# Performance work log

Hardware: AMD Instinct MI355X
Metric: run time of the kernel (lower is better)

## Reference

```python
"""Two-layer hybrid streaming-encoder trunk (chunk-causal, CHUNK = 64 frames).

Layer 0 (even): one combined input projection feeds two parallel head groups,
  A = differential attention (4 heads, two softmax maps each, learned lambda, ALiBi,
      block-causal chunk mask, swept in 128-query blocks) and
  B = chunked band attention (8 heads, own chunk + previous 8 chunks, learned
      clipped relative-position bias);
  outputs are concatenated into one output projection.
Layer 1 (odd): one combined input projection feeds
  C = multi-scale retention (4 heads, chunkwise-recurrent form, swish gate, group norm) and
  D = chunked spatial-gating token MLP (4 channel groups, 128x128 lower-triangular mixing);
  outputs concatenated into one output projection.
Every layer: x <- LN(alpha*x + mixer(x)); x <- LN(alpha*x + SwiGLU(x))  (DeepNorm post-norm).

Input  x: (BATCH, SEQ, D_MODEL) float32.  Output: (BATCH, SEQ, D_MODEL).
"""
import math
import jax, jax.numpy as jnp
from jax import lax

D_MODEL = 1024
BATCH = 4
SEQ = 8192
DEPTH = 2

CHUNK = 64
Q_BLOCK = 128
HEAD_DIM = 64
A_HEADS = 4
A_VDIM = 2 * HEAD_DIM
B_HEADS = 8
B_LEFT_CHUNKS = 8
REL_CLIP = 128
C_HEADS = 4
C_QK_DIM = 64
C_V_DIM = 128
D_CHUNK = 128
D_GROUPS = 4
D_WIDTH = 512
D_FF = -(-(8 * D_MODEL) // (3 * 256)) * 256

A_W = A_HEADS * A_VDIM
B_W = B_HEADS * HEAD_DIM
C_W = C_HEADS * C_V_DIM
C_QK_W = C_HEADS * C_QK_DIM
IN_EVEN = 3 * A_W + 3 * B_W
IN_ODD = 2 * C_QK_W + 2 * C_W + 2 * D_WIDTH
MIX_EVEN = A_W + B_W
MIX_ODD = C_W + D_WIDTH
N_EVEN = (DEPTH + 1) // 2
N_ODD = DEPTH // 2
ALPHA = (2.0 * DEPTH) ** 0.25
BETA = (8.0 * DEPTH) ** -0.25
LN_EPS = 1e-5
NEG_INF = -1e30


def layer_norm(x, g, b):
    xf = x.astype(jnp.float32)
    mu = jnp.mean(xf, -1, keepdims=True)
    var = jnp.mean(jnp.square(xf - mu), -1, keepdims=True)
    return ((xf - mu) * lax.rsqrt(var + LN_EPS)).astype(x.dtype) * g + b


def rms_norm(x, g):
    xf = x.astype(jnp.float32)
    return (xf * lax.rsqrt(jnp.mean(xf * xf, -1, keepdims=True) + LN_EPS)).astype(x.dtype) * g


def group_norm_heads(x, g, b):
    xf = x.astype(jnp.float32)
    mu = jnp.mean(xf, -1, keepdims=True)
    var = jnp.mean(jnp.square(xf - mu), -1, keepdims=True)
    y = ((xf - mu) * lax.rsqrt(var + LN_EPS)).astype(x.dtype)
    return y.reshape(x.shape[0], x.shape[1], -1) * g + b


def alibi_slopes(n_heads):
    return 2.0 ** (-8.0 * jnp.arange(1, n_heads + 1, dtype=jnp.float32) / n_heads)


def diff_attention(q, k, v, lam, lam_init, subln_g):
    bsz, seq, h, _, d = q.shape
    nb = seq // Q_BLOCK
    kpos = jnp.arange(seq)
    slopes = alibi_slopes(h)
    scale = d ** -0.5

    def one_block(args):
        qb, i = args
        tq = i * Q_BLOCK + jnp.arange(Q_BLOCK)
        s = jnp.einsum('bqhmd,bkhmd->bhmqk', qb, k).astype(jnp.float32) * scale
        dist = jnp.abs(tq[:, None] - kpos[None, :]).astype(jnp.float32)
        allowed = (kpos[None, :] // CHUNK) <= (tq[:, None] // CHUNK)
        bias = jnp.where(allowed[None], -slopes[:, None, None] * dist[None], NEG_INF)
        p = jax.nn.softmax(s + bias[None, :, None], axis=-1)
        w = (p[:, :, 0] - lam * p[:, :, 1]).astype(v.dtype)
        return jnp.einsum('bhqk,bkhe->bqhe', w, v)

    qbs = q.reshape(bsz, nb, Q_BLOCK, h, 2, d).swapaxes(0, 1)
    o = lax.map(one_block, (qbs, jnp.arange(nb)))
    o = o.swapaxes(0, 1).reshape(bsz, seq, h, 2 * d)
    o = rms_norm(o, subln_g) * (1.0 - lam_init)
    return o.reshape(bsz, seq, h * 2 * d)


def band_attention(q, k, v, rel_bias):
    bsz, seq, h, d = q.shape
    nc = seq // CHUNK
    nband = B_LEFT_CHUNKS + 1
    pad = B_LEFT_CHUNKS * CHUNK
    band = nband * CHUNK
    rel = pad + jnp.arange(CHUNK)[:, None] - jnp.arange(band)[None, :]
    bias = rel_bias.astype(jnp.float32)[:, jnp.clip(rel, -REL_CLIP, REL_CLIP) + REL_CLIP]
    key_pos = (jnp.arange(nc)[:, None] - B_LEFT_CHUNKS) * CHUNK + jnp.arange(band)[None, :]
    valid = key_pos >= 0
    scale = d ** -0.5

    def one_seq(args):
        qs, ks, vs = args
        qc = qs.reshape(nc, CHUNK, h, d)
        kp = jnp.pad(ks, ((pad, 0), (0, 0), (0, 0))).reshape(nc + B_LEFT_CHUNKS, CHUNK, h, d)
        vp = jnp.pad(vs, ((pad, 0), (0, 0), (0, 0))).reshape(nc + B_LEFT_CHUNKS, CHUNK, h, d)
        kb = jnp.concatenate([kp[j:j + nc] for j in range(nband)], axis=1)
        vb = jnp.concatenate([vp[j:j + nc] for j in range(nband)], axis=1)
        s = jnp.einsum('cqhd,ckhd->hcqk', qc, kb).astype(jnp.float32) * scale + bias[:, None]
        s = jnp.where(valid[None, :, None, :], s, NEG_INF)
        p = jax.nn.softmax(s, axis=-1).astype(vs.dtype)
        return jnp.einsum('hcqk,ckhd->cqhd', p, vb).reshape(seq, h * d)

    return lax.map(one_seq, (q, k, v))


def retention(q, k, v):
    bsz, seq, h, dk = q.shape
    dv = v.shape[-1]
    nc = seq // CHUNK
    log_gamma = jnp.log(1.0 - 2.0 ** (-5.0 - jnp.arange(h, dtype=jnp.float32)))
    idx = jnp.arange(CHUNK, dtype=jnp.float32)
    diff = idx[:, None] - idx[None, :]
    decay_mask = jnp.where(diff >= 0, jnp.exp(log_gamma[:, None, None] * jnp.maximum(diff, 0.0)), 0.0)
    q_decay = jnp.exp(log_gamma[:, None] * (idx + 1.0))
    k_decay = jnp.exp(log_gamma[:, None] * (CHUNK - 1.0 - idx))
    chunk_decay = jnp.exp(log_gamma * CHUNK)

    def to_chunks(t):
        return t.astype(jnp.float32).reshape(bsz, nc, CHUNK, h, t.shape[-1]).transpose(1, 0, 3, 2, 4)

    qc, kc, vc = to_chunks(q), to_chunks(k * dk ** -0.5), to_chunks(v)
    scores = jnp.einsum('cbhld,cbhmd->cbhlm', qc, kc) * decay_mask
    inner = jnp.einsum('cbhlm,cbhme->cbhle', scores, vc)
    kv = jnp.einsum('cbhmd,hm,cbhme->cbhde', kc, k_decay, vc)

    def step(state, kv_c):
        return chunk_decay[None, :, None, None] * state + kv_c, state

    _, prev = lax.scan(step, jnp.zeros((bsz, h, dk, dv), jnp.float32), kv)
    cross = jnp.einsum('cbhld,cbhde->cbhle', qc, prev) * q_decay[:, :, None]
    o = (inner + cross).transpose(1, 0, 3, 2, 4).reshape(bsz, seq, h, dv)
    return o.astype(q.dtype)


def spatial_gating(z, w_s, b_s, ln_g, ln_b):
    bsz, seq, _ = z.shape
    u, v = jnp.split(z, 2, axis=-1)
    v = layer_norm(v, ln_g, ln_b)
    gw = D_WIDTH // D_GROUPS
    vc = v.reshape(bsz, seq // D_CHUNK, D_CHUNK, D_GROUPS, gw)
    causal = jnp.tril(jnp.ones((D_CHUNK, D_CHUNK), dtype=bool))
    ws = jnp.where(causal[None], w_s, 0)
    mixed = jnp.einsum('gts,bnsgc->bntgc', ws, vc) + b_s.T[:, :, None]
    return u * mixed.reshape(bsz, seq, D_WIDTH)


def swiglu(x, w_gate, w_up, w_down):
    return (jax.nn.silu(x @ w_gate) * (x @ w_up)) @ w_down


def setup_inputs(seed: int = 0) -> dict:
    key = jax.random.key(seed)
    ks = jax.random.split(key, 26)
    f32 = jnp.float32

    def nrm(k, shape, std):
        return jax.random.normal(k, shape, f32) * std

    ne, no = N_EVEN, N_ODD
    return {
        'x': nrm(ks[0], (BATCH, SEQ, D_MODEL), 1.0),
        'w_in_even': nrm(ks[1], (ne, D_MODEL, IN_EVEN), D_MODEL ** -0.5),
        'lam_q1': nrm(ks[2], (ne, HEAD_DIM), 0.1),
        'lam_k1': nrm(ks[3], (ne, HEAD_DIM), 0.1),
        'lam_q2': nrm(ks[4], (ne, HEAD_DIM), 0.1),
        'lam_k2': nrm(ks[5], (ne, HEAD_DIM), 0.1),
        'diff_subln_g': 1.0 + nrm(ks[6], (ne, A_VDIM), 0.02),
        'rel_bias': nrm(ks[7], (ne, B_HEADS, 2 * REL_CLIP + 1), 0.1),
        'w_out_even': nrm(ks[8], (ne, MIX_EVEN, D_MODEL), BETA * MIX_EVEN ** -0.5),
        'w_in_odd': nrm(ks[9], (no, D_MODEL, IN_ODD), D_MODEL ** -0.5),
        'ret_gn_g': 1.0 + nrm(ks[10], (no, C_W), 0.02),
        'ret_gn_b': nrm(ks[11], (no, C_W), 0.02),
        'sgu_ln_g': 1.0 + nrm(ks[12], (no, D_WIDTH), 0.02),
        'sgu_ln_b': nrm(ks[13], (no, D_WIDTH), 0.02),
        'sgu_w': nrm(ks[14], (no, D_GROUPS, D_CHUNK, D_CHUNK), D_CHUNK ** -0.5),
        'sgu_b': 1.0 + nrm(ks[15], (no, D_GROUPS, D_CHUNK), 0.02),
        'w_out_odd': nrm(ks[16], (no, MIX_ODD, D_MODEL), BETA * MIX_ODD ** -0.5),
        'ln_mix_g': 1.0 + nrm(ks[17], (DEPTH, D_MODEL), 0.02),
        'ln_mix_b': nrm(ks[18], (DEPTH, D_MODEL), 0.02),
        'ffn_w_gate': nrm(ks[19], (DEPTH, D_MODEL, D_FF), D_MODEL ** -0.5),
        'ffn_w_up': nrm(ks[20], (DEPTH, D_MODEL, D_FF), D_MODEL ** -0.5),
        'ffn_w_down': nrm(ks[21], (DEPTH, D_FF, D_MODEL), BETA * D_FF ** -0.5),
        'ln_ffn_g': 1.0 + nrm(ks[22], (DEPTH, D_MODEL), 0.02),
        'ln_ffn_b': nrm(ks[23], (DEPTH, D_MODEL), 0.02),
    }


def reference(x, w_in_even, lam_q1, lam_k1, lam_q2, lam_k2, diff_subln_g, rel_bias, w_out_even,
              w_in_odd, ret_gn_g, ret_gn_b, sgu_ln_g, sgu_ln_b, sgu_w, sgu_b, w_out_odd,
              ln_mix_g, ln_mix_b, ffn_w_gate, ffn_w_up, ffn_w_down, ln_ffn_g, ln_ffn_b):
    bsz, seq, _ = x.shape
    for l in range(DEPTH):
        j = l // 2
        if l % 2 == 0:
            hproj = x @ w_in_even[j]
            qa, ka, va, qb, kb, vb = jnp.split(
                hproj, [A_W, 2 * A_W, 3 * A_W, 3 * A_W + B_W, 3 * A_W + 2 * B_W], axis=-1)
            lam_init = 0.8 - 0.6 * math.exp(-0.3 * l)
            lam = (jnp.exp(jnp.sum(lam_q1[j].astype(jnp.float32) * lam_k1[j].astype(jnp.float32)))
                   - jnp.exp(jnp.sum(lam_q2[j].astype(jnp.float32) * lam_k2[j].astype(jnp.float32)))
                   + lam_init)
            o_a = diff_attention(qa.reshape(bsz, seq, A_HEADS, 2, HEAD_DIM),
                                 ka.reshape(bsz, seq, A_HEADS, 2, HEAD_DIM),
                                 va.reshape(bsz, seq, A_HEADS, A_VDIM),
                                 lam, lam_init, diff_subln_g[j])
            o_b = band_attention(qb.reshape(bsz, seq, B_HEADS, HEAD_DIM),
                                 kb.reshape(bsz, seq, B_HEADS, HEAD_DIM),
                                 vb.reshape(bsz, seq, B_HEADS, HEAD_DIM),
                                 rel_bias[j])
            mix = jnp.concatenate([o_a, o_b], axis=-1) @ w_out_even[j]
        else:
            hproj = x @ w_in_odd[j]
            qc, kc, vc, gc, zd = jnp.split(
                hproj, [C_QK_W, 2 * C_QK_W, 2 * C_QK_W + C_W, 2 * C_QK_W + 2 * C_W], axis=-1)
            o_c = retention(qc.reshape(bsz, seq, C_HEADS, C_QK_DIM),
                            kc.reshape(bsz, seq, C_HEADS, C_QK_DIM),
                            vc.reshape(bsz, seq, C_HEADS, C_V_DIM))
            o_c = group_norm_heads(o_c, ret_gn_g[j], ret_gn_b[j]) * jax.nn.silu(gc)
            o_d = spatial_gating(jax.nn.gelu(zd), sgu_w[j], sgu_b[j], sgu_ln_g[j], sgu_ln_b[j])
            mix = jnp.concatenate([o_c, o_d], axis=-1) @ w_out_odd[j]
        x = layer_norm(ALPHA * x + mix, ln_mix_g[l], ln_mix_b[l])
        x = layer_norm(ALPHA * x + swiglu(x, ffn_w_gate[l], ffn_w_up[l], ffn_w_down[l]),
                       ln_ffn_g[l], ln_ffn_b[l])
    return x
```

## Files before the change

### kernel.hip

```cpp
#include <hip/hip_runtime.h>
#include <cstdio>
#include <cstdint>

typedef unsigned short bf16_t;
#define DEV __device__ __forceinline__

constexpr int BATCH = 4, SEQ = 8192, DM = 1024, MTOK = BATCH * SEQ;
constexpr int IN_EVEN = 3072, IN_ODD = 2560, DFF = 2816;
constexpr float ALPHA = 1.4142135623730951f, LN_EPS = 1e-5f;

constexpr size_t MiB = 1u << 20;
constexpr size_t WS_CTL = 0;
constexpr size_t WS_WINE = 1 * MiB;
constexpr size_t WS_WOUTE = 7 * MiB;
constexpr size_t WS_WINO = 9 * MiB;
constexpr size_t WS_WOUTO = 14 * MiB;
constexpr size_t WS_WGU0 = 16 * MiB;
constexpr size_t WS_WDN0 = 27 * MiB;
constexpr size_t WS_WGU1 = 33 * MiB;
constexpr size_t WS_WDN1 = 44 * MiB;
constexpr size_t WS_SGUW = 50 * MiB;
constexpr size_t WS_KN2 = 50 * MiB + 512 * 1024;
constexpr size_t WS_XB = 52 * MiB;
constexpr size_t WS_HP = 116 * MiB;
// ... 347 lines not shown
#pragma unroll
                for (int m = 0; m < 4; ++m)
#pragma unroll
                    for (int n = 0; n < 2; ++n) acc[a][b][m][n] = (f32x4){0.f, 0.f, 0.f, 0.f};
        cur = nxt; cA = nA; cB = nB; ++ui;
        if constexpr (ALIGN_EPI) { if (wr == 1) PG8_BAR; }
    }
    PG8_WAIT_V(0);
    if constexpr (!ALIGN_EPI) { if (wr == 0) PG8_BAR; }
    PG8_BAR;
    if constexpr (Epi::AFTER_DRAIN) { E.fused(acc, cur, wr, wc, fr, fq, lds, wid, lane); S.done(cur); }
#undef PG8_SA
#undef PG8_SB
#undef PG8_STAGE
#undef PG8_LDA
#undef PG8_LDB
#undef PG8_MMA
#undef PG8_WAIT_V
#undef PG8_WAIT_L
#undef PG8_BAR
#undef PG8_SCHED
}
}
#define LAS __attribute__((address_space(3)))
typedef float f32x4 __attribute__((ext_vector_type(4)));
typedef unsigned u32x4 __attribute__((ext_vector_type(4)));
typedef unsigned u32x2 __attribute__((ext_vector_type(2)));
constexpr int NWAVES = 8, NTHR = 512;
constexpr int LDS_BYTES = 147456;
constexpr int NPHASE = 17;
#ifndef PROBE_DUP
#define PROBE_DUP 0u
#endif

struct Args { const float* in[24]; float* out; unsigned char* ws; int ph_lo, ph_hi; };
typedef const __attribute__((address_space(4))) unsigned char* kptr_t;
DEV const float* kin(kptr_t kp, int k) { return *(const float* const __attribute__((address_space(4)))*)(kp + 8 * k); }
DEV float* kout(kptr_t kp) { return *(float* const __attribute__((address_space(4)))*)(kp + 192); }
DEV unsigned char* kws(kptr_t kp) { return *(unsigned char* const __attribute__((address_space(4)))*)(kp + 200); }
static_assert(sizeof(Args) == 216, "Args layout");

DEV float wave_sum(float v) {
#pragma unroll
    for (int o = 1; o < 64; o <<= 1) v += __shfl_xor(v, o);
    return v;
}
DEV unsigned pk2(float lo, float hi) { return pg8::cvt_pk_bf16(lo, hi); }

DEV void p0_transpose_item(const float* W, int K, int N, bf16_t* WT, int mode, LAS float* scr, int item, int lane) {
    const int nblk = N / 32, kb = item / nblk, nb = item % nblk, k0 = 64 * kb, n0 = 32 * nb;
#pragma unroll 8
    for (int i = 0; i < 32; ++i) { const int kk = 2 * i + (lane >> 5); scr[kk * 33 + (lane & 31)] = W[(size_t)(k0 + kk) * N + n0 + (lane & 31)]; }
    asm volatile("s_waitcnt lgkmcnt(0)" ::: "memory");
    const int c = lane & 7;
#pragma unroll
    for (int j = 0; j < 4; ++j) { const int nl = (lane >> 3) + 8 * j, n = n0 + nl; const LAS float* s = scr + (8 * c) * 33 + nl;
        const int r = mode == 0 ? n : (256 * (n >> 7) + (n & 127) + (mode == 2 ? 128 : 0));
        u32x4 o; o.x = pk2(s[0 * 33], s[1 * 33]); o.y = pk2(s[2 * 33], s[3 * 33]); o.z = pk2(s[4 * 33], s[5 * 33]); o.w = pk2(s[6 * 33], s[7 * 33]);
        *(u32x4*)(WT + (size_t)r * K + k0 + 8 * c) = o; }
    asm volatile("s_waitcnt lgkmcnt(0)" ::: "memory");
}
DEV void p0_prologue(kptr_t kp, LAS unsigned char* lds, int gw, int NGW, int wave, int lane) {
    LAS float* scr = (LAS float*)(lds + wave * 16384);
    unsigned char* ws = kws(kp);
    constexpr int I_INE = (DM / 64) * (IN_EVEN / 32), I_SQ = (DM / 64) * (DM / 32), I_INO = (DM / 64) * (IN_ODD / 32), I_GU = (DM / 64) * (DFF / 32), I_DN = (DFF / 64) * (DM / 32);
    constexpr int NITEMS = I_INE + 2 * I_SQ + I_INO + 4 * I_GU + 2 * I_DN;
// ... 9 lines not shown
        else if ((r -= I_GU) < I_GU) { W = kin(kp, 20) + (size_t)DM * DFF; K = DM; N = DFF; mode = 2; dst = (bf16_t*)(ws + WS_WGU1); }
        else if ((r -= I_GU) < I_DN) { W = kin(kp, 21); K = DFF; N = DM; dst = (bf16_t*)(ws + WS_WDN0); }
        else { r -= I_DN; W = kin(kp, 21) + (size_t)DM * DFF; K = DFF; N = DM; dst = (bf16_t*)(ws + WS_WDN1); }
        p0_transpose_item(W, K, N, dst, mode, scr, r, lane);
    }
    { bf16_t* wsb = (bf16_t*)(ws + WS_SGUW);
      for (int i = gw * 64 + lane; i < 4 * 128 * 128; i += NGW * 64) { const int t = (i >> 7) & 127, sx = i & 127; wsb[i] = sx <= t ? f2bf(kin(kp, 14)[i]) : (bf16_t)0; } }
    const f32x4* x4 = (const f32x4*)kin(kp, 0); u32x2* o2 = (u32x2*)(ws + WS_XB);
    for (size_t i = (size_t)gw * 64 + lane; i < (size_t)MTOK * DM / 4; i += (size_t)NGW * 64) { const f32x4 v = x4[i]; u32x2 w; w.x = pk2(v.x, v.y); w.y = pk2(v.z, v.w); o2[i] = w; }
}
DEV void ln_phase(const float* Y, const float* g, const float* b, float* XF, bf16_t* XB, int gw, int NGW, int lane) {
    f32x4 gv[4], bv[4];
#pragma unroll
    for (int j = 0; j < 4; ++j) { gv[j] = ((const f32x4*)g)[lane + 64 * j]; bv[j] = ((const f32x4*)b)[lane + 64 * j]; }
    for (int m = gw; m < MTOK; m += NGW) {
        const f32x4* xr = (const f32x4*)(Y + (size_t)m * DM) + lane;
        f32x4 v[4]; float s = 0.f;
#pragma unroll
        for (int j = 0; j < 4; ++j) { v[j] = xr[64 * j]; s += (v[j].x + v[j].y) + (v[j].z + v[j].w); }
        const float mean = wave_sum(s) * (1.f / DM); float s2 = 0.f;
#pragma unroll
        for (int j = 0; j < 4; ++j) { v[j] = v[j] - mean; s2 += (v[j].x * v[j].x + v[j].y * v[j].y) + (v[j].z * v[j].z + v[j].w * v[j].w); }
        const float rstd = rsqrtf(wave_sum(s2) * (1.f / DM) + LN_EPS);
        f32x4* of = (f32x4*)(XF + (size_t)m * DM) + lane; u32x2* ob = (u32x2*)(XB + (size_t)m * DM) + lane;
#pragma unroll
        for (int j = 0; j < 4; ++j) { const f32x4 o = v[j] * rstd * gv[j] + bv[j]; of[64 * j] = o; u32x2 w; w.x = pk2(o.x, o.y); w.y = pk2(o.z, o.w); ob[64 * j] = w; }
    }
}

namespace att {
typedef short bf16x8 __attribute__((ext_vector_type(8)));
typedef short s16x4 __attribute__((ext_vector_type(4)));
typedef float f32x16 __attribute__((ext_vector_type(16)));
constexpr int KROW = 272, VROW = 320;
constexpr int KT_BYTES = 64 * KROW, VT_BYTES = 64 * VROW, STAGE = KT_BYTES + VT_BYTES;
constexpr int LDS_WSF = 2 * STAGE;
constexpr int LDS_TAB = LDS_WSF + 8 * 256;
constexpr int LDS_PM = LDS_TAB + 2064;
constexpr int LDS_FLAG = LDS_PM + 1024;
constexpr int XROW = 132;
constexpr float LOG2E = 1.4426950408889634f, C1 = 0.125f * LOG2E;
constexpr float SKIP_T = 40.f;
DEV int crow(int reg, int hh) { return (reg & 3) + 8 * (reg >> 2) + 4 * hh; }
DEV s16x4 vtr(const LAS unsigned char* p) { typedef short v4i16_t __attribute__((ext_vector_type(4))); return __builtin_bit_cast(s16x4, __builtin_amdgcn_ds_read_tr16_b64_v4i16((LAS v4i16_t*)p)); }
#define ATT_SB() __builtin_amdgcn_sched_barrier(0)

DEV void knorm_phase(const bf16_t* __restrict__ HP, float* __restrict__ KN2, int gw, int NGW, int lane) {
    for (int t = gw; t < BATCH * 128; t += NGW) {
        float mx = 0.f;
        for (int st = 0; st < 8; ++st) { const u32x4* p = (const u32x4*)(HP + ((size_t)t * 64 + st * 8 + (lane >> 3)) * IN_EVEN + 512 + (lane & 7) * 64); float ss = 0.f;
#pragma unroll
            for (int j = 0; j < 8; ++j) { const u32x4 v = p[j]; const unsigned w[4] = {v.x, v.y, v.z, v.w};
#pragma unroll
                for (int q = 0; q < 4; ++q) { const float a = __uint_as_float(w[q] << 16), c = __uint_as_float(w[q] & 0xffff0000u); ss += a * a + c * c; } }
            mx = __builtin_fmaxf(mx, ss); }
        mx = __builtin_fmaxf(mx, __shfl_xor(mx, 8)); mx = __builtin_fmaxf(mx, __shfl_xor(mx, 16)); mx = __builtin_fmaxf(mx, __shfl_xor(mx, 32));
        if (lane < 8) KN2[(size_t)t * 8 + lane] = mx;
    }
}

template <int MODE> DEV void attn_unit(LAS unsigned char* lds, const bf16_t* __restrict__ HP, bf16_t* __restrict__ MC, int b, int hx, int qb, float lam, const float* __restrict__ subg, const float* __restrict__ relb, const float* __restrict__ KN2, int tid) {
    const int lane = tid & 63, wave = __builtin_amdgcn_readfirstlane(tid >> 6), g = wave >> 2, wq = wave & 3, r = lane & 31, hh = lane >> 5;
    constexpr int QOFF = MODE == 0 ? 0 : 1536, KOFF = MODE == 0 ? 512 : 2048, VOFF = MODE == 0 ? 1024 : 2560, NEB = MODE == 0 ? 4 : 2;
    const size_t row0 = (size_t)b * SEQ; const int q0 = qb * 128;
    const int cw = 2 * qb + (wq >> 1);
    const int kt_lo = MODE == 0 ? 0 : (2 * qb - 8 > 0 ? 2 * qb - 8 : 0), kt_hi = 2 * qb + 1;
    LAS float* wsf = (LAS float*)(lds + LDS_WSF) + wave * 64;
    LAS float* tab = (LAS float*)(lds + LDS_TAB);
    LAS float* PM = (LAS float*)(lds + LDS_PM);
    volatile LAS unsigned* flag = (volatile LAS unsigned*)(lds + LDS_FLAG);
    if (MODE == 1) { for (int i = tid; i < 514; i += NTHR) tab[i] = relb[(2 * hx + (i >= 257 ? 1 : 0)) * 257 + (i >= 257 ? i - 257 : i)] * LOG2E; }
    if (MODE == 0 && wq == 0) {
        float v0 = __builtin_sqrtf(KN2[((size_t)b * 128 + lane) * 8 + hx * 2 + g]), v1 = __builtin_sqrtf(KN2[((size_t)b * 128 + 64 + lane) * 8 + hx * 2 + g]);
#pragma unroll
        for (int o = 1; o < 64; o <<= 1) { const float t0 = __shfl_up(v0, o), t1 = __shfl_up(v1, o); if (lane >= o) { v0 = __builtin_fmaxf(v0, t0); v1 = __builtin_fmaxf(v1, t1); } }
        v1 = __builtin_fmaxf(v1, __shfl(v0, 63));
        PM[g * 128 + lane] = v0; PM[g * 128 + 64 + lane] = v1;
    }
    bf16x8 qf[4];
    { const bf16_t* qp = HP + (row0 + q0 + 32 * wq + r) * IN_EVEN + QOFF + hx * 128 + g * 64 + hh * 8;
#pragma unroll
      for (int ds = 0; ds < 4; ++ds) qf[ds] = *(const bf16x8*)(qp + 16 * ds); }
    float qn = 0.f;
    if (MODE == 0) { float ss = 0.f;
#pragma unroll
        for (int ds = 0; ds < 4; ++ds) { const u32x4 w4 = __builtin_bit_cast(u32x4, qf[ds]); const unsigned w[4] = {w4.x, w4.y, w4.z, w4.w};
#pragma unroll
            for (int q = 0; q < 4; ++q) { const float a = __uint_as_float(w[q] << 16), c = __uint_as_float(w[q] & 0xffff0000u); ss += a * a + c * c; } }
        ss += __shfl_xor(ss, 32); qn = __builtin_sqrtf(ss) * (C1 * 1.001f); }
    f32x16 o[NEB];
#pragma unroll
    for (int eb = 0; eb < NEB; ++eb)
#pragma unroll
        for (int i = 0; i < 16; ++i) o[eb][i] = 0.f;
    float mhat = 0.f, l = 0.f; bool first = true;
    const int tq = q0 + 32 * wq + r;
    const float sl2 = exp2f(-2.0f * (float)(hx + 1)) * LOG2E;
    const int srow = tid >> 4, scc = tid & 15;
    const bf16_t* kg = HP + (row0 + srow) * IN_EVEN + KOFF + hx * 128 + scc * 8;
    const bf16_t* vg = HP + (row0 + srow) * IN_EVEN + VOFF + hx * 128 + scc * 8;
    u32x4 kreg[2], vreg[2];
#define ATT_LOAD(kt) do { _Pragma("unroll") for (int i_ = 0; i_ < 2; ++i_) { const size_t ro_ = (size_t)(64 * (kt) + 32 * i_) * IN_EVEN; kreg[i_] = *(const u32x4*)(kg + ro_); vreg[i_] = *(const u32x4*)(vg + ro_); } } while (0)
#define ATT_STORE(buf) do { _Pragma("unroll") for (int i_ = 0; i_ < 2; ++i_) { *(LAS u32x4*)(lds + (buf) * STAGE + (srow + 32 * i_) * KROW + scc * 16) = kreg[i_]; \
        *(LAS u32x4*)(lds + (buf) * STAGE + KT_BYTES + (srow + 32 * i_) * VROW + scc * 16) = vreg[i_]; } } while (0)
    ATT_LOAD(kt_hi); ATT_STORE(0);
    __syncthreads();
    const int p15 = lane & 15, g4 = lane >> 4;
    const int vlane = (4 * hh + (p15 >> 2)) * VROW + ((MODE == 1 ? g * 64 : 0) + 16 * (g4 & 1) + 4 * (p15 & 3)) * 2;
    int it = 0;
    for (int kt = kt_hi; kt >= kt_lo; --kt, ++it) {
        const int buf = it & 1;
        if (kt > kt_lo) ATT_LOAD(kt - 1);
        const bool active = MODE == 0 ? (kt <= cw) : (kt <= cw && kt >= cw - 8);
        if (active) {
            const LAS unsigned char* Kb = lds + buf * STAGE; const LAS unsigned char* Vb = Kb + KT_BYTES;
            f32x16 s0, s1;
#pragma unroll
            for (int i = 0; i < 16; ++i) { s0[i] = 0.f; s1[i] = 0.f; }
#pragma unroll
            for (int ds = 0; ds < 4; ++ds) {
                const bf16x8 k0 = *(const LAS bf16x8*)(Kb + r * KROW + g * 128 + ds * 32 + hh * 16);
                const bf16x8 k1 = *(const LAS bf16x8*)(Kb + (32 + r) * KROW + g * 128 + ds * 32 + hh * 16);
                s0 = __builtin_amdgcn_mfma_f32_32x32x16_bf16(k0, qf[ds], s0, 0, 0, 0);
                s1 = __builtin_amdgcn_mfma_f32_32x32x16_bf16(k1, qf[ds], s1, 0, 0, 0);
            }
            bf16x8 vfa[2], vfb[2];
#define ATT_LOADV(dst, u) do { const LAS unsigned char* vp_ = Vb + vlane + (16 * ((u) / (NEB / 2))) * VROW + (2 * ((u) % (NEB / 2))) * 64; _Pragma("unroll") for (int e_ = 0; e_ < 2; ++e_) { \
        const s16x4 lo_ = vtr(vp_ + e_ * 64), hi_ = vtr(vp_ + e_ * 64 + 8 * VROW); dst[e_] = (bf16x8){lo_[0], lo_[1], lo_[2], lo_[3], hi_[0], hi_[1], hi_[2], hi_[3]}; } } while (0)
            ATT_SB(); ATT_LOADV(vfa, 0); ATT_SB();
            const int dbase = tq - (64 * kt + 4 * hh);
            if (MODE == 0) {
                const float df = (float)dbase, nm = -mhat, nsl = -sl2;
#pragma unroll
                for (int i = 0; i < 16; ++i) { const float of = (float)((i & 3) + 8 * (i >> 2));
                    s0[i] = __builtin_fmaf(s0[i], C1, __builtin_fmaf(__builtin_fabsf(df - of), nsl, nm)); s1[i] = __builtin_fmaf(s1[i], C1, __builtin_fmaf(__builtin_fabsf(df - of - 32.f), nsl, nm)); }
            } else {
                if (kt <= cw - 3) { const float tf = tab[g * 257 + 256] - mhat;
#pragma unroll
                    for (int i = 0; i < 16; ++i) { s0[i] = __builtin_fmaf(s0[i], C1, tf); s1[i] = __builtin_fmaf(s1[i], C1, tf); }
                } else {
#pragma unroll
                    for (int i = 0; i < 16; ++i) { const int off = (i & 3) + 8 * (i >> 2); int r0 = dbase - off, r1 = r0 - 32;
                        r0 = r0 < -128 ? -128 : (r0 > 128 ? 128 : r0); r1 = r1 < -128 ? -128 : (r1 > 128 ? 128 : r1);
                        s0[i] = __builtin_fmaf(s0[i], C1, tab[g * 257 + 128 + r0] - mhat); s1[i] = __builtin_fmaf(s1[i], C1, tab[g * 257 + 128 + r1] - mhat); }
                }
            }
            float rm = __builtin_fmaxf(s0[0], s1[0]);
#pragma unroll
            for (int i = 1; i < 16; ++i) rm = __builtin_fmaxf(rm, __builtin_fmaxf(s0[i], s1[i]));
            rm = __builtin_fmaxf(rm, __shfl_xor(rm, 32));
            if (first || __any(rm > 8.f)) {
                const float dl = first ? rm : __builtin_fmaxf(rm, 0.f), f = first ? 0.f : __builtin_amdgcn_exp2f(-dl); mhat += dl; l *= f;
#pragma unroll
                for (int i = 0; i < 16; ++i) { s0[i] -= dl; s1[i] -= dl; }
                if (hh == 0) wsf[r] = f;
#pragma unroll
                for (int i = 0; i < 16; ++i) { const float fr = wsf[crow(i, hh)];
#pragma unroll
                    for (int eb = 0; eb < NEB; ++eb) o[eb][i] *= fr; }
                first = false;
            }
            float ls = 0.f;
#pragma unroll
            for (int i = 0; i < 16; ++i) { s0[i] = __builtin_amdgcn_exp2f(s0[i]); s1[i] = __builtin_amdgcn_exp2f(s1[i]); ls += s0[i] + s1[i]; }
            l += ls;
            bf16x8 pa[4];
#pragma unroll
            for (int s = 0; s < 2; ++s) {
                u32x4 w0, w1;
                w0.x = pk2(s0[8 * s + 0], s0[8 * s + 1]); w0.y = pk2(s0[8 * s + 2], s0[8 * s + 3]); w0.z = pk2(s0[8 * s + 4], s0[8 * s + 5]); w0.w = pk2(s0[8 * s + 6], s0[8 * s + 7]);
                w1.x = pk2(s1[8 * s + 0], s1[8 * s + 1]); w1.y = pk2(s1[8 * s + 2], s1[8 * s + 3]); w1.z = pk2(s1[8 * s + 4], s1[8 * s + 5]); w1.w = pk2(s1[8 * s + 6], s1[8 * s + 7]);
                pa[s] = __builtin_bit_cast(bf16x8, w0); pa[2 + s] = __builtin_bit_cast(bf16x8, w1);
            }
#define ATT_MMA(vf, u) do { _Pragma("unroll") for (int e_ = 0; e_ < 2; ++e_) { const int eb_ = 2 * ((u) % (NEB / 2)) + e_; o[eb_] = __builtin_amdgcn_mfma_f32_32x32x16_bf16(pa[(u) / (NEB / 2)], vf[e_], o[eb_], 0, 0, 0); } } while (0)
            ATT_SB(); ATT_LOADV(vfb, 1); ATT_SB(); ATT_MMA(vfa, 0); ATT_SB(); ATT_LOADV(vfa, 2); ATT_SB(); ATT_MMA(vfb, 1); ATT_SB(); ATT_LOADV(vfb, 3); ATT_SB(); ATT_MMA(vfa, 2); ATT_SB();
            if constexpr (NEB == 4) { ATT_LOADV(vfa, 4); ATT_SB(); ATT_MMA(vfb, 3); ATT_SB(); ATT_LOADV(vfb, 5); ATT_SB(); ATT_MMA(vfa, 4); ATT_SB(); ATT_LOADV(vfa, 6); ATT_SB(); ATT_MMA(vfb, 5); ATT_SB(); ATT_LOADV(vfb, 7); ATT_SB(); ATT_MMA(vfa, 6); ATT_SB(); ATT_MMA(vfb, 7); ATT_SB(); }
            else { ATT_MMA(vfb, 3); ATT_SB(); }
#undef ATT_MMA
#undef ATT_LOADV
        }
        if (MODE == 0) {
            bool dn = true;
            if (kt > 0) { const float ub = qn * PM[g * 128 + kt - 1] - sl2 * (float)(tq - (64 * kt - 1)); dn = !first && (ub < mhat - SKIP_T); }
            const bool wd = __all(dn);
            if (lane == 0) flag[(it & 1) * 8 + wave] = wd ? 1u : 0u;
        }
        if (kt > kt_lo) ATT_STORE(buf ^ 1);
        __syncthreads();
        if (MODE == 0) { unsigned a = 1u;
#pragma unroll
            for (int w = 0; w < 8; ++w) a &= flag[(it & 1) * 8 + w];
            if (a) break; }
    }
#undef ATT_LOAD
#undef ATT_STORE
    l += __shfl_xor(l, 32);
    if (hh == 0) wsf[r] = 1.0f / l;
#pragma unroll
    for (int i = 0; i < 16; ++i) { const float fr = wsf[crow(i, hh)];
#pragma unroll
        for (int eb = 0; eb < NEB; ++eb) o[eb][i] *= fr; }
    LAS float* X = (LAS float*)lds;
    const int xr = 32 * wq, rrow = xr + (lane >> 1), half = lane & 1;
    const size_t tok = row0 + q0 + rrow;
    if (MODE == 0) {
        if (g == 1) {
#pragma unroll
            for (int eb = 0; eb < NEB; ++eb)
#pragma unroll
                for (int i = 0; i < 16; ++i) X[(xr + crow(i, hh)) * XROW + 32 * eb + r] = o[eb][i];
        }
        __syncthreads();
        if (g == 0) {
#pragma unroll
            for (int eb = 0; eb < NEB; ++eb)
#pragma unroll
                for (int i = 0; i < 16; ++i) { const int ix = (xr + crow(i, hh)) * XROW + 32 * eb + r; X[ix] = o[eb][i] - lam * X[ix]; }
            f32x4 v[16]; float ss = 0.f;
#pragma unroll
            for (int j = 0; j < 16; ++j) { v[j] = *(const LAS f32x4*)(X + rrow * XROW + 64 * half + 4 * j); ss += (v[j].x * v[j].x + v[j].y * v[j].y) + (v[j].z * v[j].z + v[j].w * v[j].w); }
            ss += __shfl_xor(ss, 1);
            const float rs = rsqrtf(ss * (1.f / 128.f) + LN_EPS) * 0.8f;
            bf16_t* op = MC + tok * DM + hx * 128 + 64 * half;
#pragma unroll
            for (int j = 0; j < 8; ++j) { const f32x4 g0 = *(const f32x4*)(subg + 64 * half + 8 * j), g1 = *(const f32x4*)(subg + 64 * half + 8 * j + 4); const f32x4 a0 = v[2 * j] * rs * g0, a1 = v[2 * j + 1] * rs * g1;
                u32x4 w; w.x = pk2(a0.x, a0.y); w.y = pk2(a0.z, a0.w); w.z = pk2(a1.x, a1.y); w.w = pk2(a1.z, a1.w); *(u32x4*)(op + 8 * j) = w; }
        }
    } else {
#pragma unroll
        for (int eb = 0; eb < NEB; ++eb)
#pragma unroll
            for (int i = 0; i < 16; ++i) X[(xr + crow(i, hh)) * XROW + g * 64 + 32 * eb + r] = o[eb][i];
        f32x4 v[8];
#pragma unroll
        for (int j = 0; j < 8; ++j) v[j] = *(const LAS f32x4*)(X + rrow * XROW + g * 64 + 32 * half + 4 * j);
        bf16_t* op = MC + tok * DM + 512 + hx * 128 + g * 64 + 32 * half;
#pragma unroll
        for (int j = 0; j < 4; ++j) { const f32x4 a0 = v[2 * j], a1 = v[2 * j + 1]; u32x4 w; w.x = pk2(a0.x, a0.y); w.y = pk2(a0.z, a0.w); w.z = pk2(a1.x, a1.y); w.w = pk2(a1.z, a1.w); *(u32x4*)(op + 8 * j) = w; }
    }
    __syncthreads();
}

DEV void attn_phase(LAS unsigned char* lds, kptr_t kp, const bf16_t* HP, bf16_t* MC, const float* KN2, unsigned* qctr, int tid) {
    float s1 = 0.f, s2 = 0.f;
    { const float* q1 = kin(kp, 2); const float* k1 = kin(kp, 3); const float* q2 = kin(kp, 4); const float* k2 = kin(kp, 5);
      for (int d = 0; d < 64; ++d) { s1 += q1[d] * k1[d]; s2 += q2[d] * k2[d]; } }
    const float lam = expf(s1) - expf(s2) + 0.2f;
    volatile LAS unsigned* slot = (volatile LAS unsigned*)(lds + LDS_FLAG + 64);
    for (;;) {
        if (tid == 0) *slot = __hip_atomic_fetch_add(qctr, 1u, __ATOMIC_RELAXED, __HIP_MEMORY_SCOPE_AGENT);
        __syncthreads();
        const int idx = (int)*slot;
        if (idx >= 2048) break;
        if (idx < 1024) { const int qb = 63 - (idx >> 4), hx = 3 - ((idx >> 2) & 3), b = idx & 3;
            attn_unit<0>(lds, HP, MC, b, hx, qb, lam, kin(kp, 6), nullptr, KN2, tid); }
        else { const int id = idx - 1024;
            attn_unit<1>(lds, HP, MC, id >> 8, (id >> 6) & 3, id & 63, 0.f, nullptr, kin(kp, 7), nullptr, tid); }
    }
    __syncthreads();
}
#undef ATT_SB
}

namespace mix1 {
using att::bf16x8; using att::s16x4; using att::f32x16; using att::crow; using att::vtr;
constexpr int VSTR = 1088;
constexpr float LOG2E = 1.4426950408889634f;
DEV float lg2gamma(int h) { return __builtin_log2f(1.f - __builtin_amdgcn_exp2f(-5.f - (float)h)); }
DEV bf16x8 trpair(const LAS unsigned char* p, int hi_off) { const s16x4 lo = vtr(p), hi = vtr(p + hi_off); return (bf16x8){lo[0], lo[1], lo[2], lo[3], hi[0], hi[1], hi[2], hi[3]}; }

template <int KSTR, bool KSCALE> DEV void stage_kv(LAS unsigned char* lds, const bf16_t* __restrict__ HP, size_t tok0, int tid) {
    constexpr int VOFFB = 64 * KSTR;
#pragma unroll
    for (int i = 0; i < 4; ++i) { const int ck = tid + NTHR * i, row = ck >> 5, cc = ck & 31;
        u32x4 v = *(const u32x4*)(HP + (tok0 + row) * IN_ODD + 256 + cc * 8);
        if (KSCALE) { const float f = 0.125f * __builtin_amdgcn_exp2f((float)(63 - row) * lg2gamma(cc >> 3));
            unsigned w[4] = {v.x, v.y, v.z, v.w};
#pragma unroll
            for (int j = 0; j < 4; ++j) w[j] = pk2(__uint_as_float(w[j] << 16) * f, __uint_as_float(w[j] & 0xffff0000u) * f);
            v = (u32x4){w[0], w[1], w[2], w[3]}; }
        *(LAS u32x4*)(lds + row * KSTR + cc * 16) = v; }
#pragma unroll
    for (int i = 0; i < 8; ++i) { const int ck = tid + NTHR * i, row = ck >> 6, cc = ck & 63;
        *(LAS u32x4*)(lds + VOFFB + row * VSTR + cc * 16) = *(const u32x4*)(HP + (tok0 + row) * IN_ODD + 512 + cc * 8); }
}

// ... 301 lines not shown
```

Before: 2.596 ms.

## Pipeline attention K/V via direct global-to-LDS loads and software-pipelined softmax/PV

Replaces register-staged K/V double buffering with global_load_lds_dwordx4 into a 4-slot XOR-swizzled LDS ring, prefetching two tiles ahead and syncing with vmcnt-counted barriers. The inner loop is software-pipelined: the PV MFMAs of the previous tile are interleaved with exp/pack of the current tile's scores, and the rescale is deferred one iteration. Q is pre-scaled by the softmax constant, the bias is folded into the score accumulator init, and the early-exit test now uses a tracked true max. It adds an epilogue for the last pending PV and a debug probe macro that is off by default. The deferred rescaling and inline asm touching m0 make the code more complex and carry correctness risk.

```diff
diff --git a/kernel.hip b/kernel.hip
--- a/kernel.hip
+++ b/kernel.hip
@@ -403,6 +403,7 @@
 #ifndef PROBE_DUP
 #define PROBE_DUP 0u
 #endif
+#define ATT_PROBE 0
 
 struct Args { const float* in[24]; float* out; unsigned char* ws; int ph_lo, ph_hi; };
 typedef const __attribute__((address_space(4))) unsigned char* kptr_t;
@@ -478,12 +479,15 @@
 typedef short bf16x8 __attribute__((ext_vector_type(8)));
 typedef short s16x4 __attribute__((ext_vector_type(4)));
 typedef float f32x16 __attribute__((ext_vector_type(16)));
-constexpr int KROW = 272, VROW = 320;
-constexpr int KT_BYTES = 64 * KROW, VT_BYTES = 64 * VROW, STAGE = KT_BYTES + VT_BYTES;
-constexpr int LDS_WSF = 2 * STAGE;
+constexpr int KT_BYTES = 16384, SLOT = 32768, NSLOT = 4;
+constexpr int LDS_WSF = NSLOT * SLOT;
 constexpr int LDS_TAB = LDS_WSF + 8 * 256;
 constexpr int LDS_PM = LDS_TAB + 2064;
 constexpr int LDS_FLAG = LDS_PM + 1024;
+static_assert(LDS_FLAG + 128 <= LDS_BYTES - 64, "attention LDS map");
+DEV void glds16(const void* gsrc, unsigned lds_dst) { unsigned keep;
+    asm volatile("s_mov_b32 %0, m0\n\ts_mov_b32 m0, %2\n\ts_nop 0\n\tglobal_load_lds_dwordx4 %1, off\n\ts_mov_b32 m0, %0" : "=&s"(keep) : "v"(gsrc), "s"(lds_dst) : "memory"); }
+#define ATT_WAITBAR(N) asm volatile("s_waitcnt vmcnt(" #N ") lgkmcnt(0)\n\ts_barrier" ::: "memory")
 constexpr int XROW = 132;
 constexpr float LOG2E = 1.4426950408889634f, C1 = 0.125f * LOG2E;
 constexpr float SKIP_T = 40.f;
@@ -523,129 +527,128 @@
         v1 = __builtin_fmaxf(v1, __shfl(v0, 63));
         PM[g * 128 + lane] = v0; PM[g * 128 + 64 + lane] = v1;
     }
-    bf16x8 qf[4];
-    { const bf16_t* qp = HP + (row0 + q0 + 32 * wq + r) * IN_EVEN + QOFF + hx * 128 + g * 64 + hh * 8;
-#pragma unroll
-      for (int ds = 0; ds < 4; ++ds) qf[ds] = *(const bf16x8*)(qp + 16 * ds); }
-    float qn = 0.f;
-    if (MODE == 0) { float ss = 0.f;
-#pragma unroll
-        for (int ds = 0; ds < 4; ++ds) { const u32x4 w4 = __builtin_bit_cast(u32x4, qf[ds]); const unsigned w[4] = {w4.x, w4.y, w4.z, w4.w};
-#pragma unroll
-            for (int q = 0; q < 4; ++q) { const float a = __uint_as_float(w[q] << 16), c = __uint_as_float(w[q] & 0xffff0000u); ss += a * a + c * c; } }
-        ss += __shfl_xor(ss, 32); qn = __builtin_sqrtf(ss) * (C1 * 1.001f); }
+    bf16x8 qf[4]; float qn = 0.f;
+    { const bf16_t* qp = HP + (row0 + q0 + 32 * wq + r) * IN_EVEN + QOFF + hx * 128 + g * 64 + hh * 8; float ss = 0.f;
+#pragma unroll
+      for (int ds = 0; ds < 4; ++ds) { const u32x4 w4 = *(const u32x4*)(qp + 16 * ds); const unsigned w[4] = {w4.x, w4.y, w4.z, w4.w}; unsigned o4[4];
+#pragma unroll
+          for (int q = 0; q < 4; ++q) { o4[q] = pk2(__uint_as_float(w[q] << 16) * C1, __uint_as_float(w[q] & 0xffff0000u) * C1);
+              const float a = __uint_as_float(o4[q] << 16), c = __uint_as_float(o4[q] & 0xffff0000u); ss += a * a + c * c; }
+          qf[ds] = __builtin_bit_cast(bf16x8, (u32x4){o4[0], o4[1], o4[2], o4[3]}); }
+      ss += __shfl_xor(ss, 32); qn = __builtin_sqrtf(ss) * 1.001f; }
     f32x16 o[NEB];
 #pragma unroll
     for (int eb = 0; eb < NEB; ++eb)
 #pragma unroll
         for (int i = 0; i < 16; ++i) o[eb][i] = 0.f;
-    float mhat = 0.f, l = 0.f; bool first = true;
+    float mhat = 0.f, mtrue = -1e30f, l = 0.f, fpend = 1.f; bool pend = false, have = false; int vlast = 0, plast = 0;
     const int tq = q0 + 32 * wq + r;
     const float sl2 = exp2f(-2.0f * (float)(hx + 1)) * LOG2E;
-    const int srow = tid >> 4, scc = tid & 15;
-    const bf16_t* kg = HP + (row0 + srow) * IN_EVEN + KOFF + hx * 128 + scc * 8;
-    const bf16_t* vg = HP + (row0 + srow) * IN_EVEN + VOFF + hx * 128 + scc * 8;
-    u32x4 kreg[2], vreg[2];
-#define ATT_LOAD(kt) do { _Pragma("unroll") for (int i_ = 0; i_ < 2; ++i_) { const size_t ro_ = (size_t)(64 * (kt) + 32 * i_) * IN_EVEN; kreg[i_] = *(const u32x4*)(kg + ro_); vreg[i_] = *(const u32x4*)(vg + ro_); } } while (0)
-#define ATT_STORE(buf) do { _Pragma("unroll") for (int i_ = 0; i_ < 2; ++i_) { *(LAS u32x4*)(lds + (buf) * STAGE + (srow + 32 * i_) * KROW + scc * 16) = kreg[i_]; \
-        *(LAS u32x4*)(lds + (buf) * STAGE + KT_BYTES + (srow + 32 * i_) * VROW + scc * 16) = vreg[i_]; } } while (0)
-    ATT_LOAD(kt_hi); ATT_STORE(0);
-    __syncthreads();
+    const unsigned lds0 = (unsigned)(unsigned long long)lds;
+    const bf16_t* ksrc[2]; const bf16_t* vsrc[2];
+#pragma unroll
+    for (int j = 0; j < 2; ++j) { const int srow = 8 * wave + 4 * j + (lane >> 4), pc = lane & 15;
+        ksrc[j] = HP + (row0 + srow) * IN_EVEN + KOFF + hx * 128 + (pc ^ (srow & 15)) * 8;
+        vsrc[j] = HP + (row0 + srow) * IN_EVEN + VOFF + hx * 128 + (pc ^ ((srow & 3) << 2)) * 8; }
+    const unsigned dst0 = (unsigned)__builtin_amdgcn_readfirstlane((int)(lds0 + wave * 2048));
+#define ATT_ISSUE(ktr, slot) do { const int ktc_ = (ktr) > kt_lo ? (ktr) : kt_lo; const size_t to_ = (size_t)(64 * ktc_) * IN_EVEN; const unsigned sd_ = dst0 + (unsigned)(slot) * SLOT; \
+        glds16(ksrc[0] + to_, sd_); glds16(ksrc[1] + to_, sd_ + 1024); glds16(vsrc[0] + to_, sd_ + KT_BYTES); glds16(vsrc[1] + to_, sd_ + KT_BYTES + 1024); } while (0)
+    ATT_ISSUE(kt_hi, 0); ATT_ISSUE(kt_hi - 1, 1);
     const int p15 = lane & 15, g4 = lane >> 4;
-    const int vlane = (4 * hh + (p15 >> 2)) * VROW + ((MODE == 1 ? g * 64 : 0) + 16 * (g4 & 1) + 4 * (p15 & 3)) * 2;
-    int it = 0;
-    for (int kt = kt_hi; kt >= kt_lo; --kt, ++it) {
-        const int buf = it & 1;
-        if (kt > kt_lo) ATT_LOAD(kt - 1);
-        const bool active = MODE == 0 ? (kt <= cw) : (kt <= cw && kt >= cw - 8);
-        if (active) {
-            const LAS unsigned char* Kb = lds + buf * STAGE; const LAS unsigned char* Vb = Kb + KT_BYTES;
-            f32x16 s0, s1;
-#pragma unroll
-            for (int i = 0; i < 16; ++i) { s0[i] = 0.f; s1[i] = 0.f; }
-#pragma unroll
-            for (int ds = 0; ds < 4; ++ds) {
-                const bf16x8 k0 = *(const LAS bf16x8*)(Kb + r * KROW + g * 128 + ds * 32 + hh * 16);
-                const bf16x8 k1 = *(const LAS bf16x8*)(Kb + (32 + r) * KROW + g * 128 + ds * 32 + hh * 16);
-                s0 = __builtin_amdgcn_mfma_f32_32x32x16_bf16(k0, qf[ds], s0, 0, 0, 0);
-                s1 = __builtin_amdgcn_mfma_f32_32x32x16_bf16(k1, qf[ds], s1, 0, 0, 0);
-            }
-            bf16x8 vfa[2], vfb[2];
-#define ATT_LOADV(dst, u) do { const LAS unsigned char* vp_ = Vb + vlane + (16 * ((u) / (NEB / 2))) * VROW + (2 * ((u) % (NEB / 2))) * 64; _Pragma("unroll") for (int e_ = 0; e_ < 2; ++e_) { \
-        const s16x4 lo_ = vtr(vp_ + e_ * 64), hi_ = vtr(vp_ + e_ * 64 + 8 * VROW); dst[e_] = (bf16x8){lo_[0], lo_[1], lo_[2], lo_[3], hi_[0], hi_[1], hi_[2], hi_[3]}; } } while (0)
-            ATT_SB(); ATT_LOADV(vfa, 0); ATT_SB();
-            const int dbase = tq - (64 * kt + 4 * hh);
-            if (MODE == 0) {
-                const float df = (float)dbase, nm = -mhat, nsl = -sl2;
-#pragma unroll
-                for (int i = 0; i < 16; ++i) { const float of = (float)((i & 3) + 8 * (i >> 2));
-                    s0[i] = __builtin_fmaf(s0[i], C1, __builtin_fmaf(__builtin_fabsf(df - of), nsl, nm)); s1[i] = __builtin_fmaf(s1[i], C1, __builtin_fmaf(__builtin_fabsf(df - of - 32.f), nsl, nm)); }
-            } else {
-                if (kt <= cw - 3) { const float tf = tab[g * 257 + 256] - mhat;
-#pragma unroll
-                    for (int i = 0; i < 16; ++i) { s0[i] = __builtin_fmaf(s0[i], C1, tf); s1[i] = __builtin_fmaf(s1[i], C1, tf); }
-                } else {
-#pragma unroll
-                    for (int i = 0; i < 16; ++i) { const int off = (i & 3) + 8 * (i >> 2); int r0 = dbase - off, r1 = r0 - 32;
-                        r0 = r0 < -128 ? -128 : (r0 > 128 ? 128 : r0); r1 = r1 < -128 ? -128 : (r1 > 128 ? 128 : r1);
-                        s0[i] = __builtin_fmaf(s0[i], C1, tab[g * 257 + 128 + r0] - mhat); s1[i] = __builtin_fmaf(s1[i], C1, tab[g * 257 + 128 + r1] - mhat); }
-                }
-            }
-            float rm = __builtin_fmaxf(s0[0], s1[0]);
-#pragma unroll
-            for (int i = 1; i < 16; ++i) rm = __builtin_fmaxf(rm, __builtin_fmaxf(s0[i], s1[i]));
-            rm = __builtin_fmaxf(rm, __shfl_xor(rm, 32));
-            if (first || __any(rm > 8.f)) {
-                const float dl = first ? rm : __builtin_fmaxf(rm, 0.f), f = first ? 0.f : __builtin_amdgcn_exp2f(-dl); mhat += dl; l *= f;
-#pragma unroll
-                for (int i = 0; i < 16; ++i) { s0[i] -= dl; s1[i] -= dl; }
-                if (hh == 0) wsf[r] = f;
-#pragma unroll
-                for (int i = 0; i < 16; ++i) { const float fr = wsf[crow(i, hh)];
-#pragma unroll
-                    for (int eb = 0; eb < NEB; ++eb) o[eb][i] *= fr; }
-                first = false;
-            }
-            float ls = 0.f;
-#pragma unroll
-            for (int i = 0; i < 16; ++i) { s0[i] = __builtin_amdgcn_exp2f(s0[i]); s1[i] = __builtin_amdgcn_exp2f(s1[i]); ls += s0[i] + s1[i]; }
-            l += ls;
-            bf16x8 pa[4];
-#pragma unroll
-            for (int s = 0; s < 2; ++s) {
-                u32x4 w0, w1;
-                w0.x = pk2(s0[8 * s + 0], s0[8 * s + 1]); w0.y = pk2(s0[8 * s + 2], s0[8 * s + 3]); w0.z = pk2(s0[8 * s + 4], s0[8 * s + 5]); w0.w = pk2(s0[8 * s + 6], s0[8 * s + 7]);
-                w1.x = pk2(s1[8 * s + 0], s1[8 * s + 1]); w1.y = pk2(s1[8 * s + 2], s1[8 * s + 3]); w1.z = pk2(s1[8 * s + 4], s1[8 * s + 5]); w1.w = pk2(s1[8 * s + 6], s1[8 * s + 7]);
-                pa[s] = __builtin_bit_cast(bf16x8, w0); pa[2 + s] = __builtin_bit_cast(bf16x8, w1);
-            }
-#define ATT_MMA(vf, u) do { _Pragma("unroll") for (int e_ = 0; e_ < 2; ++e_) { const int eb_ = 2 * ((u) % (NEB / 2)) + e_; o[eb_] = __builtin_amdgcn_mfma_f32_32x32x16_bf16(pa[(u) / (NEB / 2)], vf[e_], o[eb_], 0, 0, 0); } } while (0)
-            ATT_SB(); ATT_LOADV(vfb, 1); ATT_SB(); ATT_MMA(vfa, 0); ATT_SB(); ATT_LOADV(vfa, 2); ATT_SB(); ATT_MMA(vfb, 1); ATT_SB(); ATT_LOADV(vfb, 3); ATT_SB(); ATT_MMA(vfa, 2); ATT_SB();
-            if constexpr (NEB == 4) { ATT_LOADV(vfa, 4); ATT_SB(); ATT_MMA(vfb, 3); ATT_SB(); ATT_LOADV(vfb, 5); ATT_SB(); ATT_MMA(vfa, 4); ATT_SB(); ATT_LOADV(vfa, 6); ATT_SB(); ATT_MMA(vfb, 5); ATT_SB(); ATT_LOADV(vfb, 7); ATT_SB(); ATT_MMA(vfa, 6); ATT_SB(); ATT_MMA(vfb, 7); ATT_SB(); }
-            else { ATT_MMA(vfb, 3); ATT_SB(); }
+    int kaddr[4], vaddr[NEB];
+#pragma unroll
+    for (int ds = 0; ds < 4; ++ds) kaddr[ds] = r * 256 + (((g * 8 + ds * 2 + hh) ^ (r & 15)) << 4);
+#pragma unroll
+    for (int eb = 0; eb < NEB; ++eb) vaddr[eb] = KT_BYTES + (4 * hh + (p15 >> 2)) * 256 + ((((MODE == 1 ? 8 * g : 0) + 4 * eb + 2 * (g4 & 1) + ((p15 & 3) >> 1)) ^ ((p15 >> 2) << 2)) << 4) + 8 * (p15 & 1);
+    ATT_WAITBAR(4);
+    u32x4 paA[4], paB[4];
+#pragma unroll
+    for (int n = 0; n < 4; ++n) { paA[n] = (u32x4){0u, 0u, 0u, 0u}; paB[n] = paA[n]; }
+    int it = 0, kt = kt_hi; bool fin = false;
+#define ATT_LOADV(dst, VB, u) do { _Pragma("unroll") for (int e_ = 0; e_ < 2; ++e_) { const LAS unsigned char* vp_ = (VB) + vaddr[2 * ((u) % (NEB / 2)) + e_] + 4096 * ((u) / (NEB / 2)); \
+        const s16x4 lo_ = vtr(vp_), hi_ = vtr(vp_ + 2048); dst[e_] = (bf16x8){lo_[0], lo_[1], lo_[2], lo_[3], hi_[0], hi_[1], hi_[2], hi_[3]}; } } while (0)
+#define ATT_MMA(PP, vf, u) do { _Pragma("unroll") for (int e_ = 0; e_ < 2; ++e_) { const int eb_ = 2 * ((u) % (NEB / 2)) + e_; o[eb_] = __builtin_amdgcn_mfma_f32_32x32x16_bf16(__builtin_bit_cast(bf16x8, PP[(u) / (NEB / 2)]), vf[e_], o[eb_], 0, 0, 0); } } while (0)
+#define ATT_CHUNK(POUT, c) do { constexpr int j_ = (c) & 7; float x0_, x1_; if ((c) < 8) { x0_ = s0[2 * j_]; x1_ = s0[2 * j_ + 1]; } else { x0_ = s1[2 * j_]; x1_ = s1[2 * j_ + 1]; } \
+        rm = __builtin_fmaxf(rm, __builtin_fmaxf(x0_, x1_)); const float p0_ = __builtin_amdgcn_exp2f(x0_), p1_ = __builtin_amdgcn_exp2f(x1_); ls += p0_ + p1_; POUT[(c) >> 2][(c) & 3] = pk2(p0_, p1_); } while (0)
+#define ATT_ITER(PIN, POUT, PSEL) do { \
+        ATT_ISSUE(kt - 2, (it + 2) & 3);                  \
+        const bool active = MODE == 0 ? (kt <= cw) : (kt <= cw && kt >= cw - 8); \
+        if (active) { \
+            const LAS unsigned char* Kb = lds + (it & 3) * SLOT; const LAS unsigned char* Vp = lds + vlast * SLOT; \
+            f32x16 s0, s1; const int dbase = tq - (64 * kt + 4 * hh); \
+            if (MODE == 0) { const float bl = -sl2 * (float)dbase - mhat, bl1 = bl + 32.f * sl2;        \
+                _Pragma("unroll") for (int i = 0; i < 16; ++i) { const float of = (float)((i & 3) + 8 * (i >> 2)); s0[i] = __builtin_fmaf(of, sl2, bl); s1[i] = __builtin_fmaf(of, sl2, bl1); } \
+                if (kt == cw) { const float df = (float)dbase, s2 = 2.f * sl2;                            \
+                    _Pragma("unroll") for (int i = 0; i < 16; ++i) { const float of = (float)((i & 3) + 8 * (i >> 2)); s0[i] = __builtin_fmaf(__builtin_fminf(df - of, 0.f), s2, s0[i]); s1[i] = __builtin_fmaf(__builtin_fminf(df - of - 32.f, 0.f), s2, s1[i]); } } \
+            } else { \
+                if (kt <= cw - 3) { const float tf = tab[g * 257 + 256] - mhat; _Pragma("unroll") for (int i = 0; i < 16; ++i) { s0[i] = tf; s1[i] = tf; } } \
+                else { _Pragma("unroll") for (int i = 0; i < 16; ++i) { const int off = (i & 3) + 8 * (i >> 2); int r0 = dbase - off, r1 = r0 - 32; \
+                        r0 = r0 < -128 ? -128 : (r0 > 128 ? 128 : r0); r1 = r1 < -128 ? -128 : (r1 > 128 ? 128 : r1); s0[i] = tab[g * 257 + 128 + r0] - mhat; s1[i] = tab[g * 257 + 128 + r1] - mhat; } } \
+            } \
+            { bf16x8 ka0, ka1, kb0, kb1;                   \
+              ATT_SB(); ka0 = *(const LAS bf16x8*)(Kb + kaddr[0]); ka1 = *(const LAS bf16x8*)(Kb + kaddr[0] + 8192); kb0 = *(const LAS bf16x8*)(Kb + kaddr[1]); kb1 = *(const LAS bf16x8*)(Kb + kaddr[1] + 8192); ATT_SB(); \
+              s0 = __builtin_amdgcn_mfma_f32_32x32x16_bf16(ka0, qf[0], s0, 0, 0, 0); s1 = __builtin_amdgcn_mfma_f32_32x32x16_bf16(ka1, qf[0], s1, 0, 0, 0); ATT_SB(); \
+              ka0 = *(const LAS bf16x8*)(Kb + kaddr[2]); ka1 = *(const LAS bf16x8*)(Kb + kaddr[2] + 8192); ATT_SB(); \
+              s0 = __builtin_amdgcn_mfma_f32_32x32x16_bf16(kb0, qf[1], s0, 0, 0, 0); s1 = __builtin_amdgcn_mfma_f32_32x32x16_bf16(kb1, qf[1], s1, 0, 0, 0); ATT_SB(); \
+              kb0 = *(const LAS bf16x8*)(Kb + kaddr[3]); kb1 = *(const LAS bf16x8*)(Kb + kaddr[3] + 8192); ATT_SB(); \
+              s0 = __builtin_amdgcn_mfma_f32_32x32x16_bf16(ka0, qf[2], s0, 0, 0, 0); s1 = __builtin_amdgcn_mfma_f32_32x32x16_bf16(ka1, qf[2], s1, 0, 0, 0); ATT_SB(); \
+              s0 = __builtin_amdgcn_mfma_f32_32x32x16_bf16(kb0, qf[3], s0, 0, 0, 0); s1 = __builtin_amdgcn_mfma_f32_32x32x16_bf16(kb1, qf[3], s1, 0, 0, 0); ATT_SB(); } \
+            float rm = -1e30f, ls = 0.f; \
+            { bf16x8 vfa[2], vfb[2];                     \
+                ATT_SB(); ATT_LOADV(vfa, Vp, 0); ATT_LOADV(vfb, Vp, 1); ATT_SB(); \
+                if constexpr (NEB == 4) { \
+                    ATT_MMA(PIN, vfa, 0); ATT_SB(); ATT_CHUNK(POUT, 0); ATT_CHUNK(POUT, 1); ATT_SB(); ATT_LOADV(vfa, Vp, 2); ATT_SB(); ATT_MMA(PIN, vfb, 1); ATT_SB(); ATT_CHUNK(POUT, 2); ATT_CHUNK(POUT, 3); ATT_SB(); ATT_LOADV(vfb, Vp, 3); ATT_SB(); \
+                    ATT_MMA(PIN, vfa, 2); ATT_SB(); ATT_CHUNK(POUT, 4); ATT_CHUNK(POUT, 5); ATT_SB(); ATT_LOADV(vfa, Vp, 4); ATT_SB(); ATT_MMA(PIN, vfb, 3); ATT_SB(); ATT_CHUNK(POUT, 6); ATT_CHUNK(POUT, 7); ATT_SB(); ATT_LOADV(vfb, Vp, 5); ATT_SB(); \
+                    ATT_MMA(PIN, vfa, 4); ATT_SB(); ATT_CHUNK(POUT, 8); ATT_CHUNK(POUT, 9); ATT_SB(); ATT_LOADV(vfa, Vp, 6); ATT_SB(); ATT_MMA(PIN, vfb, 5); ATT_SB(); ATT_CHUNK(POUT, 10); ATT_CHUNK(POUT, 11); ATT_SB(); ATT_LOADV(vfb, Vp, 7); ATT_SB(); \
+                    ATT_MMA(PIN, vfa, 6); ATT_SB(); ATT_CHUNK(POUT, 12); ATT_CHUNK(POUT, 13); ATT_SB(); ATT_MMA(PIN, vfb, 7); ATT_SB(); ATT_CHUNK(POUT, 14); ATT_CHUNK(POUT, 15); ATT_SB(); \
+                } else { \
+                    ATT_MMA(PIN, vfa, 0); ATT_SB(); ATT_CHUNK(POUT, 0); ATT_CHUNK(POUT, 1); ATT_CHUNK(POUT, 2); ATT_CHUNK(POUT, 3); ATT_SB(); ATT_LOADV(vfa, Vp, 2); ATT_SB(); ATT_MMA(PIN, vfb, 1); ATT_SB(); ATT_CHUNK(POUT, 4); ATT_CHUNK(POUT, 5); ATT_CHUNK(POUT, 6); ATT_CHUNK(POUT, 7); ATT_SB(); ATT_LOADV(vfb, Vp, 3); ATT_SB(); \
+                    ATT_MMA(PIN, vfa, 2); ATT_SB(); ATT_CHUNK(POUT, 8); ATT_CHUNK(POUT, 9); ATT_CHUNK(POUT, 10); ATT_CHUNK(POUT, 11); ATT_SB(); ATT_MMA(PIN, vfb, 3); ATT_SB(); ATT_CHUNK(POUT, 12); ATT_CHUNK(POUT, 13); ATT_CHUNK(POUT, 14); ATT_CHUNK(POUT, 15); ATT_SB(); \
+                } \
+            } \
+            have = true; vlast = it & 3; plast = PSEL; \
+            rm = __builtin_fmaxf(rm, __shfl_xor(rm, 32)); mtrue = __builtin_fmaxf(mtrue, mhat + rm); l += ls; \
+            if (pend) {                                    \
+                if (hh == 0) wsf[r] = fpend; \
+                _Pragma("unroll") for (int i = 0; i < 16; ++i) { const float fr = wsf[crow(i, hh)]; _Pragma("unroll") for (int eb = 0; eb < NEB; ++eb) o[eb][i] *= fr; } } \
+            pend = __any(rm > 8.f);                       \
+            if (pend) { const float dl = __builtin_fmaxf(rm, 0.f); fpend = __builtin_amdgcn_exp2f(-dl); mhat += dl; l *= fpend; } \
+        } \
+        if (MODE == 0) {                                   \
+            bool dn = true; \
+            if (kt > 0) { const float ub = qn * PM[g * 128 + kt - 1] - sl2 * (float)(tq - (64 * kt - 1)); dn = ub < mtrue - SKIP_T; } \
+            const bool wd = __all(dn); \
+            if (lane == 0) flag[(it & 1) * 8 + wave] = wd ? 1u : 0u; } \
+        ATT_WAITBAR(4);                                    \
+        fin = (kt == kt_lo); \
+        if (MODE == 0) { unsigned a_ = 1u; _Pragma("unroll") for (int w = 0; w < 8; ++w) a_ &= flag[(it & 1) * 8 + w]; fin = fin || (a_ != 0u); } \
+        --kt; ++it; } while (0)
+    for (;;) { ATT_ITER(paA, paB, 1); if (fin) break; ATT_ITER(paB, paA, 0); if (fin) break; }
+#undef ATT_ITER
+#undef ATT_CHUNK
+#undef ATT_ISSUE
+    ATT_WAITBAR(0);
+    if (have) { const LAS unsigned char* Vp = lds + vlast * SLOT; bf16x8 vf[2];
+        if (plast == 1) {
+#pragma unroll
+            for (int u = 0; u < 2 * NEB; ++u) { ATT_LOADV(vf, Vp, u); ATT_MMA(paB, vf, u); } }
+        else {
+#pragma unroll
+            for (int u = 0; u < 2 * NEB; ++u) { ATT_LOADV(vf, Vp, u); ATT_MMA(paA, vf, u); } }
+        if (pend) { if (hh == 0) wsf[r] = fpend;
+#pragma unroll
+            for (int i = 0; i < 16; ++i) { const float fr = wsf[crow(i, hh)];
+#pragma unroll
+                for (int eb = 0; eb < NEB; ++eb) o[eb][i] *= fr; } } }
 #undef ATT_MMA
 #undef ATT_LOADV
-        }
-        if (MODE == 0) {
-            bool dn = true;
-            if (kt > 0) { const float ub = qn * PM[g * 128 + kt - 1] - sl2 * (float)(tq - (64 * kt - 1)); dn = !first && (ub < mhat - SKIP_T); }
-            const bool wd = __all(dn);
-            if (lane == 0) flag[(it & 1) * 8 + wave] = wd ? 1u : 0u;
-        }
-        if (kt > kt_lo) ATT_STORE(buf ^ 1);
-        __syncthreads();
-        if (MODE == 0) { unsigned a = 1u;
-#pragma unroll
-            for (int w = 0; w < 8; ++w) a &= flag[(it & 1) * 8 + w];
-            if (a) break; }
-    }
-#undef ATT_LOAD
-#undef ATT_STORE
     l += __shfl_xor(l, 32);
     if (hh == 0) wsf[r] = 1.0f / l;
 #pragma unroll
     for (int i = 0; i < 16; ++i) { const float fr = wsf[crow(i, hh)];
 #pragma unroll
         for (int eb = 0; eb < NEB; ++eb) o[eb][i] *= fr; }
+    __syncthreads();
     LAS float* X = (LAS float*)lds;
     const int xr = 32 * wq, rrow = xr + (lane >> 1), half = lane & 1;
     const size_t tok = row0 + q0 + rrow;
@@ -696,8 +699,13 @@
     for (;;) {
         if (tid == 0) *slot = __hip_atomic_fetch_add(qctr, 1u, __ATOMIC_RELAXED, __HIP_MEMORY_SCOPE_AGENT);
         __syncthreads();
-        const int idx = (int)*slot;
+        int idx = (int)*slot;
+#if ATT_PROBE
+        if (idx >= 3072) break;
+        if (idx >= 2048) idx = idx - 2048 + (ATT_PROBE == 2 ? 1024 : 0);
+#else
         if (idx >= 2048) break;
+#endif
         if (idx < 1024) { const int qb = 63 - (idx >> 4), hx = 3 - ((idx >> 2) & 3), b = idx & 3;
             attn_unit<0>(lds, HP, MC, b, hx, qb, lam, kin(kp, 6), nullptr, KN2, tid); }
         else { const int id = idx - 1024;
```

Measured after the change: 2.553 ms. About the same (-1.7%).
